# Optimization experiments

Measured on AMD Instinct MI355X. Metric: run time of the kernel, lower is better.

## Reference

```python
import math, functools
import jax, jax.numpy as jnp
from jax import lax
import numpy as np

D_MODEL = 1024
BATCH = 8
SEQ = 2048
DEPTH = 2
DEC_BATCH = 128
DEC_SEQ = 1
PAST_LEN = 16384

N_META = 16
M_INNER = D_MODEL
M_HEADDIM = 64
M_HEADS = M_INNER // M_HEADDIM
M_GROUPS = 4
M_HPG = M_HEADS // M_GROUPS
M_STATE = 128
M_CONV = 4
M_CONV_DIM = M_INNER + 2 * M_GROUPS * M_STATE
M_CHUNK = 128
H_KDIM = 128
H_HEADS = D_MODEL // H_KDIM
H_VDIM = 128
H_WIDTH = H_HEADS * H_KDIM
H_VWIDTH = H_HEADS * H_VDIM
H_CHUNK = 32
R_HEADS = 4
R_KDIM = D_MODEL // R_HEADS
R_VDIM = 2 * R_KDIM
R_QK = R_HEADS * R_KDIM
R_V = R_HEADS * R_VDIM
R_CHUNK = 128
ROPE_BASE = 10000.0
D_FF = ((8 * D_MODEL // 3 + 255) // 256) * 256
DN_ALPHA = (2 * DEPTH) ** 0.25
DN_BETA = (8 * DEPTH) ** -0.25
IN_SPLITS = (M_INNER, M_CONV_DIM, M_HEADS, H_WIDTH, H_WIDTH, H_VWIDTH, H_VWIDTH,
             R_QK, R_QK, R_V, R_V, 3 * D_MODEL)
IN_DIM = sum(IN_SPLITS)


def layer_norm(x, g, b, eps=1e-5):
    xf = x.astype(jnp.float32)
    mu = jnp.mean(xf, axis=-1, keepdims=True)
    var = jnp.mean(jnp.square(xf - mu), axis=-1, keepdims=True)
    return ((xf - mu) * lax.rsqrt(var + eps)).astype(x.dtype) * g + b


def rms_norm(x, eps=1e-6):
    xf = x.astype(jnp.float32)
    return (xf * lax.rsqrt(jnp.mean(jnp.square(xf), axis=-1, keepdims=True) + eps)).astype(x.dtype)


def causal_mask(t):
    return jnp.tril(jnp.ones((t, t), dtype=bool))


def run_chunks(step, state, xs, head_len, chunk):
    bsz, total = xs[0].shape[0], xs[0].shape[1]
    outs = []
    if head_len > 0:
        state, o = step(state, tuple(a[:, :head_len] for a in xs))
        outs.append(o)
    rest = tuple(a[:, head_len:] for a in xs)
    rest_len = total - head_len
    if rest_len <= chunk:
        state, o = step(state, rest)
        outs.append(o)
    else:
        n = rest_len // chunk
        blocks = tuple(jnp.moveaxis(a.reshape((bsz, n, chunk) + a.shape[2:]), 1, 0) for a in rest)
        state, o = lax.scan(step, state, blocks)
        outs.append(jnp.moveaxis(o, 0, 1).reshape((bsz, rest_len) + o.shape[3:]))
    y = outs[0] if len(outs) == 1 else jnp.concatenate(outs, axis=1)
    return state, y


def rotary(x, positions):
    half = x.shape[-1] // 2
    inv_freq = 1.0 / (ROPE_BASE ** jnp.linspace(0.0, 1.0, half, dtype=jnp.float32))
    ang = positions[:, None] * inv_freq[None, :]
    cos = jnp.cos(ang)[None, :, None, :]
    sin = jnp.sin(ang)[None, :, None, :]
    x1 = x[..., :half].astype(jnp.float32)
    x2 = x[..., half:].astype(jnp.float32)
    return jnp.concatenate([x1 * cos - x2 * sin, x2 * cos + x1 * sin], axis=-1).astype(x.dtype)


def ssd_step(A, state, inp):
    x, dt, Bm, Cm = inp
    T = x.shape[1]
    cum = jnp.cumsum(dt * A, axis=1)
    mask = causal_mask(T)[None, :, :, None, None]
    decay = jnp.exp(jnp.where(mask, cum[:, :, None] - cum[:, None, :], -jnp.inf))
    cb = jnp.einsum('btgn,bsgn->btsg', Cm, Bm)
    w = cb[..., None] * decay * dt[:, None]
    y = jnp.einsum('btsgh,bsghp->btghp', w, x)
    y = y + jnp.einsum('btgn,bghpn->btghp', Cm, state) * jnp.exp(cum)[..., None]
    tail = jnp.exp(cum[:, -1:] - cum) * dt
    new_state = state * jnp.exp(cum[:, -1])[..., None, None] + jnp.einsum('bsgh,bsghp,bsgn->bghpn', tail, x, Bm)
    return new_state.astype(state.dtype), y.astype(x.dtype)


def mamba_branch(z, xbc, dt_raw, conv_buf, ssm_state, p, head_len):
    b, L = xbc.shape[0], xbc.shape[1]
    xpad = jnp.concatenate([conv_buf, xbc], axis=1)
    acc = p['conv_b']
    for k in range(M_CONV):
        acc = acc + xpad[:, k:k + L] * p['conv_w'][k]
    new_buf = xpad[:, -(M_CONV - 1):]
    xbc = jax.nn.silu(acc)
    xs = xbc[..., :M_INNER].reshape(b, L, M_GROUPS, M_HPG, M_HEADDIM)
    Bm = xbc[..., M_INNER:M_INNER + M_GROUPS * M_STATE].reshape(b, L, M_GROUPS, M_STATE)
    Cm = xbc[..., M_INNER + M_GROUPS * M_STATE:].reshape(b, L, M_GROUPS, M_STATE)
    dt = jax.nn.softplus((dt_raw + p['dt_bias']).astype(jnp.float32)).reshape(b, L, M_GROUPS, M_HPG)
    A = -jnp.exp(p['a_log'].astype(jnp.float32)).reshape(M_GROUPS, M_HPG)
    state = ssm_state.reshape(b, M_GROUPS, M_HPG, M_HEADDIM, M_STATE)
    state, y = run_chunks(functools.partial(ssd_step, A), state, (xs, dt, Bm, Cm), head_len, M_CHUNK)
    y = y + p['d_skip'].reshape(M_GROUPS, M_HPG)[..., None] * xs
    y = y.reshape(b, L, M_INNER) * jax.nn.silu(z)
    y = rms_norm(y.reshape(b, L, M_GROUPS, M_INNER // M_GROUPS)).reshape(b, L, M_INNER) * p['m_norm_w']
    return y, new_buf, state.reshape(b, M_HEADS, M_HEADDIM, M_STATE)


def hgrn_step(state, inp):
    q, logf, k, v = inp
    T = q.shape[1]
    cum = jnp.cumsum(logf, axis=1)
    mask = causal_mask(T)[None, :, :, None, None]
    decay = jnp.exp(jnp.where(mask, cum[:, :, None] - cum[:, None, :], -jnp.inf))
    scores = jnp.einsum('bthk,bshk,btshk->btsh', q, k, decay)
    o = jnp.einsum('btsh,bshv->bthv', scores, v)
    o = o + jnp.einsum('bthk,bhkv->bthv', q * jnp.exp(cum), state)
    new_state = state * jnp.exp(cum[:, -1])[..., None] + jnp.einsum('bshk,bshv->bhkv', k * jnp.exp(cum[:, -1:] - cum), v)
    return new_state.astype(state.dtype), o.astype(q.dtype)


def hgrn_branch(q, f_raw, i_in, g, state, lb, p, head_len):
    b, L = q.shape[0], q.shape[1]
    q = q.reshape(b, L, H_HEADS, H_KDIM) * (H_KDIM ** -0.5)
    fz = f_raw.astype(jnp.float32).reshape(b, L, H_HEADS, H_KDIM)
    lbh = lb.astype(jnp.float32).reshape(H_HEADS, H_KDIM)
    logf = jnp.logaddexp(jnp.log(lbh), jnp.log1p(-lbh) + jax.nn.log_sigmoid(fz))
    k = ((1.0 - lbh) * jax.nn.sigmoid(-fz)).astype(q.dtype)
    v = i_in.reshape(b, L, H_HEADS, H_VDIM)
    state, o = run_chunks(hgrn_step, state, (q, logf, k, v), head_len, H_CHUNK)
    o = rms_norm(o).reshape(b, L, H_VWIDTH) * p['h_norm_w'] * jax.nn.sigmoid(g)
    return o, state


def ret_step(log_gamma, state, inp):
    q, k, v = inp
    T = q.shape[1]
    t = jnp.arange(T, dtype=jnp.float32)
    diff = (t[:, None] - t[None, :])[..., None] * log_gamma
    decay = jnp.exp(jnp.where(causal_mask(T)[..., None], diff, -jnp.inf))
    scores = jnp.einsum('bthk,bshk->bhts', q, k) * jnp.transpose(decay, (2, 0, 1))[None]
    o = jnp.einsum('bhts,bshv->bthv', scores, v)
    o = o + jnp.einsum('bthk,bhkv->bthv', q, state) * jnp.exp((t + 1.0)[:, None] * log_gamma)[None, :, :, None]
    k_dec = k * jnp.exp((T - 1.0 - t)[:, None] * log_gamma)[None, :, :, None]
    new_state = state * jnp.exp(T * log_gamma)[:, None, None] + jnp.einsum('bshk,bshv->bhkv', k_dec, v)
    return new_state.astype(state.dtype), o.astype(q.dtype)


def retention_branch(q, k, v, g, state, positions, head_len):
    b, L = q.shape[0], q.shape[1]
    q = rotary(q.reshape(b, L, R_HEADS, R_KDIM), positions)
    k = rotary(k.reshape(b, L, R_HEADS, R_KDIM), positions) * (R_KDIM ** -0.5)
    v = v.reshape(b, L, R_HEADS, R_VDIM)
    log_gamma = jnp.log(1.0 - jnp.exp2(-5.0 - jnp.arange(R_HEADS, dtype=jnp.float32)))
    state, o = run_chunks(functools.partial(ret_step, log_gamma), state, (q, k, v), head_len, R_CHUNK)
    o = rms_norm(o).reshape(b, L, R_V) * jax.nn.silu(g)
    return o, state


def trunk_layer(x, conv_buf, ssm_state, hgrn_state, ret_state, positions, head_len, lb, p):
    proj = x @ p['w_in']
    offsets = np.cumsum(IN_SPLITS)[:-1].tolist()
    (m_z, m_xbc, m_dt, h_q, h_f, h_i, h_g, r_q, r_k, r_v, r_g, gates) = jnp.split(proj, offsets, axis=-1)
    y_m, new_conv, new_ssm = mamba_branch(m_z, m_xbc, m_dt, conv_buf, ssm_state, p, head_len)
    y_h, new_hgrn = hgrn_branch(h_q, h_f, h_i, h_g, hgrn_state, lb, p, head_len)
    y_r, new_ret = retention_branch(r_q, r_k, r_v, r_g, ret_state, positions, head_len)
    g_m, g_h, g_r = jnp.split(jax.nn.sigmoid(gates), 3, axis=-1)
    mixed = g_m * (y_m @ p['w_br_m']) + g_h * (y_h @ p['w_br_h']) + g_r * (y_r @ p['w_br_r'])
    x = layer_norm(DN_ALPHA * x + mixed @ p['w_out'], p['ln1_g'], p['ln1_b'])
    hg, hu = jnp.split(x @ p['w_ffn_in'], 2, axis=-1)
    x = layer_norm(DN_ALPHA * x + (jax.nn.silu(hg) * hu) @ p['w_ffn_out'], p['ln2_g'], p['ln2_b'])
    return x, new_conv, new_ssm, new_hgrn, new_ret


def setup_inputs(seed: int = 0) -> dict:
    key = jax.random.key(seed)
    ks = jax.random.split(key, 32)

    def nrm(k, shape, scale=1.0):
        return jax.random.normal(k, shape, jnp.float32) * scale

    dt0 = jnp.exp(jax.random.uniform(ks[10], (DEPTH, M_HEADS), jnp.float32, math.log(1e-3), math.log(1e-1)))
    return {
        "x_prompt": nrm(ks[0], (BATCH, SEQ, D_MODEL)),
        "x_sample": nrm(ks[1], (DEC_BATCH, DEC_SEQ, D_MODEL)),
        "state_ssm": nrm(ks[2], (DEPTH, DEC_BATCH, M_HEADS, M_HEADDIM, M_STATE), 0.3),
        "state_conv": nrm(ks[3], (DEPTH, DEC_BATCH, M_CONV - 1, M_CONV_DIM)),
        "state_hgrn": nrm(ks[4], (DEPTH, DEC_BATCH, H_HEADS, H_KDIM, H_VDIM), 0.3),
        "state_ret": nrm(ks[5], (DEPTH, DEC_BATCH, R_HEADS, R_KDIM, R_VDIM), 0.3),
        "meta_tokens": nrm(ks[6], (N_META, D_MODEL)),
        "ln_in_g": 1.0 + nrm(ks[7], (D_MODEL,), 0.02),
        "ln_in_b": nrm(ks[8], (D_MODEL,), 0.02),
        "w_in": nrm(ks[9], (DEPTH, D_MODEL, IN_DIM), D_MODEL ** -0.5),
        "conv_w": nrm(ks[11], (DEPTH, M_CONV, M_CONV_DIM), M_CONV ** -0.5),
        "conv_b": nrm(ks[12], (DEPTH, M_CONV_DIM), 0.02),
        "dt_bias": dt0 + jnp.log(-jnp.expm1(-dt0)),
        "a_log": jnp.log(jax.random.uniform(ks[13], (DEPTH, M_HEADS), jnp.float32, 1.0, 16.0)),
        "d_skip": 1.0 + nrm(ks[14], (DEPTH, M_HEADS), 0.1),
        "m_norm_w": 1.0 + nrm(ks[15], (DEPTH, M_INNER), 0.02),
        "hgrn_lb_logits": nrm(ks[16], (DEPTH, H_WIDTH)),
        "h_norm_w": 1.0 + nrm(ks[17], (DEPTH, H_VWIDTH), 0.02),
        "w_br_m": nrm(ks[18], (DEPTH, M_INNER, D_MODEL), DN_BETA * M_INNER ** -0.5),
        "w_br_h": nrm(ks[19], (DEPTH, H_VWIDTH, D_MODEL), DN_BETA * H_VWIDTH ** -0.5),
        "w_br_r": nrm(ks[20], (DEPTH, R_V, D_MODEL), DN_BETA * R_V ** -0.5),
        "w_out": nrm(ks[21], (DEPTH, D_MODEL, D_MODEL), DN_BETA * D_MODEL ** -0.5),
        "ln1_g": 1.0 + nrm(ks[22], (DEPTH, D_MODEL), 0.02),
        "ln1_b": nrm(ks[23], (DEPTH, D_MODEL), 0.02),
        "w_ffn_in": nrm(ks[24], (DEPTH, D_MODEL, 2 * D_FF), DN_BETA * D_MODEL ** -0.5),
        "w_ffn_out": nrm(ks[25], (DEPTH, D_FF, D_MODEL), DN_BETA * D_FF ** -0.5),
# ... rest of the reference not shown
```

## Files before the change

kernel.hip:

```cpp
#ifndef EMU
#include <hip/hip_runtime.h>
#include <cstdio>
#include <cstdint>
#define DEV __device__ __forceinline__
#define HD __host__ __device__ __forceinline__
#else
#include "emu.h"
#endif

#ifndef CFG_BATCH
#define CFG_BATCH 8
#define CFG_SEQ 2048
#define CFG_DEC 128
#endif
constexpr int D = 1024, NB = CFG_BATCH, SEQ = CFG_SEQ, SB = CFG_DEC, DEPTH = 2, NMETA = 16, PAST = 16384;
constexpr int RP = NB * SEQ, ROW_META = RP, ROW_SMP = RP + NMETA, R_USED = RP + NMETA + SB, R = ((R_USED + 255) / 256) * 256;
constexpr int NCH = SEQ / 32;
constexpr int NCI = NB * NCH + 1;
constexpr int IN_DIM = 16400, PW = 16384, PWP = PW + 128, N1 = 16640;
constexpr int C_Z = 0, C_X = 1024, C_B = 2048, C_C = 2560, C_HQ = 3072, C_HF = 4096, C_HI = 5120, C_HG = 6144, C_RQ = 7168, C_RK = 8192, C_RV = 9216, C_RG = 11264, C_GATE = 13312;
constexpr int DFF = 2816;
constexpr float LN_EPS = 1e-5f, RMS_EPS = 1e-6f, DN_ALPHA = 1.41421356237f;
constexpr int ROPE_ROWS = SEQ + NMETA + 1;
constexpr size_t O_YP = 0, O_YS = O_YP + (size_t)RP * D, O_SSMP = O_YS + (size_t)SB * D, SZ_SSMP = (size_t)NB * 16 * 64 * 128, O_CONVP = O_SSMP + DEPTH * SZ_SSMP, SZ_CONVP = (size_t)NB * 3 * 2048,
// ... 324 lines not shown
    DEV void operator()(const f32x4 (&acc)[2][2][4][2], const Unit& u, int wr, int wc, int fr, int fq) const {
        const int row0 = u.pm * 256 + wr * 64 + fr;
        if (u.pn < PW / 256) {
            const int col0 = u.pn * 256 + wc * 32 + 8 * fq;
#pragma unroll
            for (int ai = 0; ai < 2; ++ai)
#pragma unroll
                for (int m = 0; m < 4; ++m) { bf16_t* rowp = P + (size_t)(row0 + ai * 128 + m * 16) * PWP + col0;
#pragma unroll
                    for (int bj = 0; bj < 2; ++bj) { const f32x4 v0 = acc[ai][bj][m][0], v1 = acc[ai][bj][m][1]; u32x4 w; w.x = pk2(v0[0], v0[1]); w.y = pk2(v0[2], v0[3]); w.z = pk2(v1[0], v1[1]); w.w = pk2(v1[2], v1[3]);
                        *(u32x4*)(rowp + bj * 128) = w; } }
        } else if (wc == 0 && fq < 2) {
#pragma unroll
            for (int ai = 0; ai < 2; ++ai)
#pragma unroll
                for (int m = 0; m < 4; ++m) { float* rowp = DT + (size_t)(row0 + ai * 128 + m * 16) * 16 + 8 * fq; *(f32x4*)rowp = acc[ai][0][m][0]; *(f32x4*)(rowp + 4) = acc[ai][0][m][1]; }
        }
    }
};
template <int MODE> struct EpiBranch {
    static constexpr bool PERM = true, AFTER_DRAIN = false;
    const bf16_t* GATE; float* MIX; bf16_t* MIXB;
    DEV void operator()(const f32x4 (&acc)[2][2][4][2], const Unit& u, int wr, int wc, int fr, int fq) const {
        const int row0 = u.pm * 256 + wr * 64 + fr, col0 = u.pn * 256 + wc * 32 + 8 * fq;
#pragma unroll
        for (int ai = 0; ai < 2; ++ai)
#pragma unroll
            for (int m = 0; m < 4; ++m) { const size_t row = (size_t)(row0 + ai * 128 + m * 16);
#pragma unroll
                for (int bj = 0; bj < 2; ++bj) { const int c = col0 + bj * 128; float g[8]; unpack8(*(const u32x4*)(GATE + row * PWP + c), g);
                    f32x4 v0 = acc[ai][bj][m][0], v1 = acc[ai][bj][m][1];
#pragma unroll
                    for (int i = 0; i < 4; ++i) { v0[i] *= sigm(g[i]); v1[i] *= sigm(g[4 + i]); }
                    float* mp = MIX + row * D + c;
                    if (MODE >= 1) { v0 += *(const f32x4*)mp; v1 += *(const f32x4*)(mp + 4); }
                    if (MODE <= 1) { *(f32x4*)mp = v0; *(f32x4*)(mp + 4) = v1; }
                    else { u32x4 w; w.x = pk2(v0[0], v0[1]); w.y = pk2(v0[2], v0[3]); w.z = pk2(v1[0], v1[1]); w.w = pk2(v1[2], v1[3]); *(u32x4*)(MIXB + row * D + c) = w; } }
                EPI_FENCE(); }
    }
};
struct EpiResid {
    static constexpr bool PERM = true, AFTER_DRAIN = false;
    const float* XIN; float* OUT;
    DEV void operator()(const f32x4 (&acc)[2][2][4][2], const Unit& u, int wr, int wc, int fr, int fq) const {
        const int row0 = u.pm * 256 + wr * 64 + fr, col0 = u.pn * 256 + wc * 32 + 8 * fq;
#pragma unroll
        for (int ai = 0; ai < 2; ++ai)
#pragma unroll
            for (int m = 0; m < 4; ++m) { const size_t off = (size_t)(row0 + ai * 128 + m * 16) * D + col0;
#pragma unroll
                for (int bj = 0; bj < 2; ++bj) { const f32x4 x0 = *(const f32x4*)(XIN + off + bj * 128), x1 = *(const f32x4*)(XIN + off + bj * 128 + 4);
                    *(f32x4*)(OUT + off + bj * 128) = x0 * DN_ALPHA + acc[ai][bj][m][0]; *(f32x4*)(OUT + off + bj * 128 + 4) = x1 * DN_ALPHA + acc[ai][bj][m][1]; }
                EPI_FENCE(); }
    }
};
struct EpiSwiGLU {
    static constexpr bool PERM = true, AFTER_DRAIN = false;
    bf16_t* H;
    DEV void operator()(const f32x4 (&acc)[2][2][4][2], const Unit& u, int wr, int wc, int fr, int fq) const {
        const int row0 = u.pm * 256 + wr * 64 + fr, col0 = u.pn * 128 + wc * 32 + 8 * fq;
#pragma unroll
        for (int ai = 0; ai < 2; ++ai)
#pragma unroll
            for (int m = 0; m < 4; ++m) { const f32x4 g0 = acc[ai][0][m][0], g1 = acc[ai][0][m][1], u0 = acc[ai][1][m][0], u1 = acc[ai][1][m][1]; u32x4 w;
                w.x = pk2(silu(g0[0]) * u0[0], silu(g0[1]) * u0[1]); w.y = pk2(silu(g0[2]) * u0[2], silu(g0[3]) * u0[3]); w.z = pk2(silu(g1[0]) * u1[0], silu(g1[1]) * u1[1]); w.w = pk2(silu(g1[2]) * u1[2], silu(g1[3]) * u1[3]);
                *(u32x4*)(H + (size_t)(row0 + ai * 128 + m * 16) * DFF + col0) = w; }
    }
};

constexpr int NXR = NMETA + SB, NXB = (NXR + 15) / 16;
template <class F> DEV void skinny_gemm(const bf16_t* A, int K, int nunits, int vcu, int G, const F& f, unsigned char* lds) {
    constexpr int NPA = (NXR * 32 + 511) / 512;
    const int tid = TID_OPAQUE(), lane = tid & 63, w = uniform(tid >> 6), quad = lane >> 4, l15 = lane & 15;
    bf16_t* As = (bf16_t*)lds; bf16_t* Bs = (bf16_t*)(lds + NXR * 264 * 2);
    const bool own = 16 * w < NXR && w < 8, ext = NXB > 8 && w < 2;
    const int nkc = K / 256;
    for (int u = vcu; u < nunits; u += G) {
        f32x4 acc[4], acc8[2];
#pragma unroll
        for (int cb = 0; cb < 4; ++cb) acc[cb] = (f32x4){0.f, 0.f, 0.f, 0.f};
        acc8[0] = acc8[1] = (f32x4){0.f, 0.f, 0.f, 0.f};
        u32x4 ra[NPA], rb[4]; const bf16_t* pbs[4];
#pragma unroll
        for (int j = 0; j < 4; ++j) { const int id = tid + 512 * j, br = id >> 5; pbs[j] = f.brow(u, br >> 4) + (size_t)(br & 15) * K + 8 * (id & 31); }
#define SK_FETCH(kc) do { _Pragma("unroll") for (int j = 0; j < NPA; ++j) { const int id = tid + 512 * j, row = id >> 5; if (row < NXR) ra[j] = *(const u32x4*)(A + (size_t)row * K + 256 * (kc) + 8 * (id & 31)); } \
// ... 10 lines not shown
#pragma unroll
                    for (int cb = 0; cb < 4; ++cb) { bfr[cb] = frag(Bs, 264, 16 * cb + l15, 32 * kk + 8 * quad); acc[cb] = mfma16(bfr[cb], a, acc[cb]); }
                    if (ext) { const bf16x8 a8 = frag(As, 264, 128 + l15, 32 * kk + 8 * quad); acc8[0] = mfma16(w == 0 ? bfr[0] : bfr[1], a8, acc8[0]); acc8[1] = mfma16(w == 0 ? bfr[2] : bfr[3], a8, acc8[1]); } } }
            lds_barrier();
            if (kc + 1 < nkc) SK_STORE();
            lds_barrier();
        }
#undef SK_FETCH
#undef SK_STORE
        if (own && 16 * w + l15 < NXR) { f.epi(u, RP + 16 * w + l15, quad, 0, acc[0], acc[2]); f.epi(u, RP + 16 * w + l15, quad, 1, acc[1], acc[3]); }
        if (ext && 128 + l15 < NXR) f.epi(u, RP + 128 + l15, quad, w, acc8[0], acc8[1]);
    }
}
DEV void dt_gemm(const bf16_t* A, const bf16_t* Wdt, float* DT, int vcu, int G) {
    const int tid = TID_OPAQUE(), lane = tid & 63, w = uniform(tid >> 6), quad = lane >> 4, l15 = lane & 15;
    if (w >= 4) return;
    for (int u = vcu; u < RP / 64; u += G) { const int row = 64 * u + 16 * w + l15; const bf16_t* pa = A + (size_t)row * 1024 + 8 * quad; const bf16_t* pb = Wdt + (size_t)l15 * 1024 + 8 * quad; f32x4 acc = {0.f, 0.f, 0.f, 0.f};
#pragma unroll 8
        for (int kk = 0; kk < 32; ++kk) acc = mfma16(*(const bf16x8*)(pb + 32 * kk), *(const bf16x8*)(pa + 32 * kk), acc);
        *(f32x4*)(DT + (size_t)row * 16 + 4 * quad) = acc; }
}
struct SkProj {
    const bf16_t* W; bf16_t* P; float* DT;
    DEV const bf16_t* brow(int u, int cb) const { return W + (size_t)(u < 256 ? 64 * u + 16 * cb : PW) * 1024; }
    DEV void epi(int u, int row, int quad, int cb, f32x4 va, f32x4 vb) const {
        if (u < 256) { bf16_t* p = P + (size_t)row * PWP + 64 * u + 16 * cb + 4 * quad; *(u32x2*)p = pk4(va); *(u32x2*)(p + 32) = pk4(vb); }
        else if (cb == 0) *(f32x4*)(DT + (size_t)row * 16 + 4 * quad) = va; }
};
template <int MODE> struct SkBranch {
    const bf16_t* W; int K; const bf16_t* GATE; float* MIX; bf16_t* MIXB;
    DEV const bf16_t* brow(int u, int cb) const { return W + (size_t)(64 * u + 16 * cb) * K; }
    DEV void one(int row, int c, f32x4 v) const { const u32x2 gw = *(const u32x2*)(GATE + (size_t)row * PWP + c);
        v[0] *= sigm(u2f(gw.x << 16)); v[1] *= sigm(u2f(gw.x & 0xffff0000u)); v[2] *= sigm(u2f(gw.y << 16)); v[3] *= sigm(u2f(gw.y & 0xffff0000u));
        float* mp = MIX + (size_t)row * D + c; if (MODE >= 1) v += *(const f32x4*)mp; if (MODE <= 1) *(f32x4*)mp = v; else *(u32x2*)(MIXB + (size_t)row * D + c) = pk4(v); }
    DEV void epi(int u, int row, int quad, int cb, f32x4 va, f32x4 vb) const { one(row, 64 * u + 16 * cb + 4 * quad, va); one(row, 64 * u + 16 * cb + 32 + 4 * quad, vb); }
};
struct SkResid { const bf16_t* W; int K; const float* XIN; float* OUT;
    DEV const bf16_t* brow(int u, int cb) const { return W + (size_t)(64 * u + 16 * cb) * K; }
    DEV void epi(int u, int row, int quad, int cb, f32x4 va, f32x4 vb) const { const size_t o = (size_t)row * D + 64 * u + 16 * cb + 4 * quad;
        *(f32x4*)(OUT + o) = *(const f32x4*)(XIN + o) * DN_ALPHA + va; *(f32x4*)(OUT + o + 32) = *(const f32x4*)(XIN + o + 32) * DN_ALPHA + vb; }
};
struct SkSwiGLU { const bf16_t* W; bf16_t* H;
    DEV const bf16_t* brow(int u, int cb) const { const int oc = 32 * u + 16 * (cb & 1); return W + (size_t)(256 * (oc / 128) + (oc % 128) + 128 * (cb >> 1)) * 1024; }
    DEV void epi(int u, int row, int quad, int cb, f32x4 g, f32x4 uu) const { f32x4 o; o[0] = silu(g[0]) * uu[0]; o[1] = silu(g[1]) * uu[1]; o[2] = silu(g[2]) * uu[2]; o[3] = silu(g[3]) * uu[3];
        *(u32x2*)(H + (size_t)row * DFF + 32 * u + 16 * cb + 4 * quad) = pk4(o); }
};
struct Frame {
    unsigned char* lds; int tid, lane, wave, vcu, G;
    const float* const* in; float* out; unsigned char* ws; unsigned* ctl;
};
enum { I_XP = 0, I_XS, I_SSM, I_CONV, I_HGRN, I_RET, I_META, I_LNG, I_LNB, I_WIN, I_CONVW, I_CONVB, I_DTB, I_ALOG, I_DSKIP, I_MNW, I_LBL, I_HNW, I_WBM, I_WBH, I_WBR, I_WOUT, I_LN1G, I_LN1B, I_WFI, I_WFO, I_LN2G, I_LN2B };

DEV void transpose_item(const float* W, int Nsrc, int K, bf16_t* WT, int kb, int n0, int sc0, int nvalid, float* scr, int lane) {
    const int k0 = 64 * kb;
    float v[32];
#pragma unroll
    for (int i = 0; i < 32; ++i) { const int kk = 2 * i + (lane >> 5), nn = lane & 31; v[i] = nn < nvalid ? W[(size_t)(k0 + kk) * Nsrc + sc0 + nn] : 0.f; }
#pragma unroll
    for (int i = 0; i < 32; ++i) scr[(2 * i + (lane >> 5)) * 33 + (lane & 31)] = v[i];
    wave_sync();
    const int c = lane & 7;
#pragma unroll
    for (int j = 0; j < 4; ++j) { const int n = (lane >> 3) + 8 * j; const float* s = scr + (8 * c) * 33 + n;
        u32x4 o; o.x = pk2(s[0 * 33], s[1 * 33]); o.y = pk2(s[2 * 33], s[3 * 33]); o.z = pk2(s[4 * 33], s[5 * 33]); o.w = pk2(s[6 * 33], s[7 * 33]);
        *(u32x4*)(WT + (size_t)(n0 + n) * K + k0 + 8 * c) = o; }
    wave_sync();
}
DEV void ln_row(const float* src, const float* g, const float* b, float* dst32, bf16_t* dstbf, int lane) {
    f32x4 v[4]; float s = 0.f;
#pragma unroll
    for (int j = 0; j < 4; ++j) { v[j] = ((const f32x4*)src)[lane + 64 * j]; s += (v[j][0] + v[j][1]) + (v[j][2] + v[j][3]); }
    const float mean = wave_sum(s) * (1.f / D); float q = 0.f;
#pragma unroll
    for (int j = 0; j < 4; ++j) { v[j] = v[j] - mean; q += (v[j][0] * v[j][0] + v[j][1] * v[j][1]) + (v[j][2] * v[j][2] + v[j][3] * v[j][3]); }
    const float rstd = 1.f / sqrtf(wave_sum(q) * (1.f / D) + LN_EPS);
#pragma unroll
    for (int j = 0; j < 4; ++j) { const f32x4 gg = ((const f32x4*)g)[lane + 64 * j], bb = ((const f32x4*)b)[lane + 64 * j]; const f32x4 o = v[j] * rstd * gg + bb;
        if (dst32) ((f32x4*)dst32)[lane + 64 * j] = o;
        if (dstbf) { u32x2 w; w.x = pk2(o[0], o[1]); w.y = pk2(o[2], o[3]); ((u32x2*)dstbf)[lane + 64 * j] = w; } }
}
DEV void p0_prologue(const Frame& F) {
    float* scr = (float*)(F.lds + F.wave * 16384);
    const int gw = F.vcu * 8 + F.wave, NGW = F.G * 8;
    constexpr int I_W1 = 16 * (N1 / 32), I_SQ = 16 * 32, I_R = 32 * 32, I_FI = 16 * (2 * DFF / 32), I_FO = (DFF / 64) * 32, I_LAYER = I_W1 + 3 * I_SQ + I_R + I_FI + I_FO;
    for (int it = gw; it < DEPTH * I_LAYER; it += NGW) {
        const int l = it / I_LAYER; int r = it % I_LAYER;
        if (r < I_W1) { const int nb = r % (N1 / 32), kb = r / (N1 / 32), n0 = 32 * nb; int sc0 = n0, nv = 32; if (n0 >= 3072 && n0 < PW) sc0 = n0 + 16; else if (n0 == PW) { sc0 = 3072; nv = 16; } else if (n0 > PW) { sc0 = 0; nv = 0; }
            transpose_item(F.in[I_WIN] + (size_t)l * 1024 * IN_DIM, IN_DIM, 1024, (bf16_t*)(F.ws + WS_W1T + l * SZ_W1T), kb, n0, sc0, nv, scr, F.lane); continue; } r -= I_W1;
        if (r < I_SQ) { transpose_item(F.in[I_WBM] + (size_t)l * 1024 * 1024, 1024, 1024, (bf16_t*)(F.ws + WS_WMT + l * SZ_WSQ), r / 32, 32 * (r % 32), 32 * (r % 32), 32, scr, F.lane); continue; } r -= I_SQ;
        if (r < I_SQ) { transpose_item(F.in[I_WBH] + (size_t)l * 1024 * 1024, 1024, 1024, (bf16_t*)(F.ws + WS_WHT + l * SZ_WSQ), r / 32, 32 * (r % 32), 32 * (r % 32), 32, scr, F.lane); continue; } r -= I_SQ;
        if (r < I_R) { transpose_item(F.in[I_WBR] + (size_t)l * 2048 * 1024, 1024, 2048, (bf16_t*)(F.ws + WS_WRT + l * SZ_WRT), r / 32, 32 * (r % 32), 32 * (r % 32), 32, scr, F.lane); continue; } r -= I_R;
        if (r < I_SQ) { transpose_item(F.in[I_WOUT] + (size_t)l * 1024 * 1024, 1024, 1024, (bf16_t*)(F.ws + WS_WOT + l * SZ_WSQ), r / 32, 32 * (r % 32), 32 * (r % 32), 32, scr, F.lane); continue; } r -= I_SQ;
        if (r < I_FI) { const int nb = r % (2 * DFF / 32), kb = r / (2 * DFF / 32), n0 = 32 * nb, tile = n0 / 256, within = n0 % 256; const int sc0 = within < 128 ? 128 * tile + within : DFF + 128 * tile + (within - 128);
            transpose_item(F.in[I_WFI] + (size_t)l * 1024 * 2 * DFF, 2 * DFF, 1024, (bf16_t*)(F.ws + WS_WFIT + l * SZ_WFIT), kb, n0, sc0, 32, scr, F.lane); continue; } r -= I_FI;
        transpose_item(F.in[I_WFO] + (size_t)l * DFF * 1024, 1024, DFF, (bf16_t*)(F.ws + WS_WFOT + l * SZ_WFOT), r / 32, 32 * (r % 32), 32 * (r % 32), 32, scr, F.lane);
    }
    float* X = (float*)(F.ws + WS_X); bf16_t* XN = (bf16_t*)(F.ws + WS_XN);
    for (int r = gw; r < R; r += NGW) {
        if (r >= R_USED) { for (int j = 0; j < 4; ++j) { ((f32x4*)(X + (size_t)r * D))[F.lane + 64 * j] = (f32x4){0.f, 0.f, 0.f, 0.f}; ((u32x2*)(XN + (size_t)r * D))[F.lane + 64 * j] = (u32x2){0u, 0u}; } continue; }
        const float* src = r < RP ? F.in[I_XP] + (size_t)r * D : (r < ROW_SMP ? F.in[I_META] + (size_t)(r - ROW_META) * D : F.in[I_XS] + (size_t)(r - ROW_SMP) * D);
        ln_row(src, F.in[I_LNG], F.in[I_LNB], X + (size_t)r * D, XN + (size_t)r * D, F.lane);
    }
    float* rope = (float*)(F.ws + WS_ROPE);
    for (int i = F.vcu * 512 + F.tid; i < ROPE_ROWS * 128; i += F.G * 512) { const int p = i >> 7, f = i & 127; const float pos = (float)(p < SEQ + NMETA ? p : PAST);
        const float inv = 1.0f / powf(10000.0f, (float)f * (1.0f / 127.0f)); const float ang = pos * inv; rope[p * 256 + f] = cosf(ang); rope[p * 256 + 128 + f] = sinf(ang); }
    float* LB = (float*)(F.ws + WS_LB);
    for (int i = F.vcu * 512 + F.tid; i < 1024; i += F.G * 512) { LB[i] = 0.f; LB[1024 + i] = 1.f / (1.f + expf(F.in[I_LBL][i] - F.in[I_LBL][1024 + i])); }
}

DEV void ln_pass(const Frame& F, const float* g, const float* b, bool last) {
    const int gw = F.vcu * 8 + F.wave, NGW = F.G * 8; const float* XPRE = (const float*)(F.ws + WS_XPRE); float* X = (float*)(F.ws + WS_X); bf16_t* XN = (bf16_t*)(F.ws + WS_XN);
    for (int r = gw; r < R_USED; r += NGW) {
        if (!last) ln_row(XPRE + (size_t)r * D, g, b, X + (size_t)r * D, XN + (size_t)r * D, F.lane);
        else if (r < RP) ln_row(XPRE + (size_t)r * D, g, b, F.out + O_YP + (size_t)r * D, nullptr, F.lane);
        else if (r >= ROW_SMP) ln_row(XPRE + (size_t)r * D, g, b, F.out + O_YS + (size_t)(r - ROW_SMP) * D, nullptr, F.lane);
    }
}
struct Mix {
    unsigned char* ws; float* out; const float* const* in; int l;
    DEV bf16_t* PROJ() const { return (bf16_t*)(ws + WS_PROJ); }  DEV const float* DT() const { return (const float*)(ws + WS_DT); }
    DEV bf16_t* YM() const { return (bf16_t*)(ws + WS_YM); }  DEV bf16_t* YH() const { return (bf16_t*)(ws + WS_YH); }  DEV bf16_t* YR() const { return (bf16_t*)(ws + WS_YR); }
    DEV float* SSQM() const { return (float*)(ws + WS_SSQM); }  DEV float* SSQH() const { return (float*)(ws + WS_SSQH); }  DEV float* SSQR() const { return (float*)(ws + WS_SSQR); }
    DEV const float* rope() const { return (const float*)(ws + WS_ROPE); }  DEV const float* lb() const { return (const float*)(ws + WS_LB) + l * 1024; }
    DEV const float* conv_w() const { return in[I_CONVW] + (size_t)l * 4 * 2048; }  DEV const float* conv_b() const { return in[I_CONVB] + (size_t)l * 2048; }
    DEV const float* dt_bias() const { return in[I_DTB] + l * 16; }  DEV const float* a_log() const { return in[I_ALOG] + l * 16; }  DEV const float* d_skip() const { return in[I_DSKIP] + l * 16; }
    DEV const float* ssm_in() const { return in[I_SSM] + l * SZ_SSMS; }  DEV const float* conv_in() const { return in[I_CONV] + l * SZ_CONVS; }  DEV const float* hgrn_in() const { return in[I_HGRN] + l * SZ_HGS; }  DEV const float* ret_in() const { return in[I_RET] + l * SZ_RETS; }
    DEV float* ssm_p() const { return out + O_SSMP + l * SZ_SSMP; }  DEV float* conv_p() const { return out + O_CONVP + l * SZ_CONVP; }  DEV float* hgrn_p() const { return out + O_HGP + l * SZ_HGP; }  DEV float* ret_p() const { return out + O_RETP + l * SZ_RETP; }
    DEV float* ssm_s() const { return out + O_SSMS + l * SZ_SSMS; }  DEV float* conv_s() const { return out + O_CONVS + l * SZ_CONVS; }  DEV float* hgrn_s() const { return out + O_HGS + l * SZ_HGS; }  DEV float* ret_s() const { return out + O_RETS + l * SZ_RETS; }
    DEV bf16_t* XC() const { return (bf16_t*)(ws + WS_XC); }  DEV bf16_t* BC() const { return (bf16_t*)(ws + WS_BC); }  DEV bf16_t* CC() const { return (bf16_t*)(ws + WS_CC); }  DEV bf16_t* XW() const { return (bf16_t*)(ws + WS_XW); }
    DEV float* HDEC() const { return (float*)(ws + WS_HDEC); }  DEV float* ECUM() const { return (float*)(ws + WS_ECUM); }  DEV float* MDEC() const { return (float*)(ws + WS_MDEC); }
};
DEV void chunk_geo(int b, int c, int& row0, int& nv, int& pos0) { if (c == 0) { row0 = ROW_META; nv = NMETA; pos0 = 0; } else { row0 = b * SEQ + (c - 1) * 32; nv = 32; pos0 = NMETA + (c - 1) * 32; } }
DEV void ci_geo(int ci, int& b, int& row0, int& nv, int& pos0) { if (ci == NB * NCH) { b = 0; row0 = ROW_META; nv = NMETA; pos0 = 0; } else { b = ci / NCH; const int cc = ci % NCH; row0 = b * SEQ + cc * 32; nv = 32; pos0 = NMETA + cc * 32; } }
DEV int ci_of(int b, int c) { return c == 0 ? NB * NCH : b * NCH + (c - 1); }
DEV float log_gamma(int h) { return log1pf(-exp2f(-5.0f - (float)h)); }

struct RetRaw { u32x4 q1, q2, k1, k2, v[4]; f32x4 c0, c1, s0, s1; };
DEV void retA_fetch(const Mix& M, int h, int ci, int tid, RetRaw& r) {
    int b, row0, nv, pos0; ci_geo(ci, b, row0, nv, pos0); (void)b; const int srow = tid >> 4, sseg = tid & 15; const u32x4 z = {0u, 0u, 0u, 0u};
    r.q1 = r.q2 = r.k1 = r.k2 = z; r.c0 = r.c1 = r.s0 = r.s1 = (f32x4){0.f, 0.f, 0.f, 0.f};
    if (srow < nv) { const bf16_t* pr = M.PROJ() + (size_t)(row0 + srow) * PWP; const float* rp = M.rope() + (size_t)(pos0 + srow) * 256 + 8 * sseg;
        r.c0 = *(const f32x4*)rp; r.c1 = *(const f32x4*)(rp + 4); r.s0 = *(const f32x4*)(rp + 128); r.s1 = *(const f32x4*)(rp + 132);
        r.q1 = *(const u32x4*)(pr + C_RQ + 256 * h + 8 * sseg); r.q2 = *(const u32x4*)(pr + C_RQ + 256 * h + 128 + 8 * sseg); r.k1 = *(const u32x4*)(pr + C_RK + 256 * h + 8 * sseg); r.k2 = *(const u32x4*)(pr + C_RK + 256 * h + 128 + 8 * sseg); }
#pragma unroll
    for (int j = 0; j < 4; ++j) { const int id = tid + 512 * j, row = id >> 6, seg = id & 63; r.v[j] = row < nv ? *(const u32x4*)(M.PROJ() + (size_t)(row0 + row) * PWP + C_RV + 512 * h + 8 * seg) : z; }
}
// ... 510 lines not shown
DEV void mix_init(Mix& M, const Frame& P, int l) { M.ws = P.ws; M.out = P.out; M.in = P.in; M.l = l; }
DEV void run_phases(Frame& F, int lo, int hi
#ifndef EMU
    , const XcdBarrier& bar
#endif
) {
#ifndef PHASE_MASK
#define PHASE_MASK 0x7ff
#endif
#define IN(k) (lo <= (k) && (k) < hi)
#define PM(b) ((PHASE_MASK >> (b)) & 1)
#ifndef EMU
#define SEAM(k) do { if (IN(k) && IN((k) + 1)) xcd_barrier(bar); } while (0)
#else
#define SEAM(k) do { } while (0)
#endif
#ifndef EMU
#define PH Frame P = F; { int t_ = F.tid; asm volatile("" : "+v"(t_)); P.tid = t_; P.lane = t_ & 63; P.wave = __builtin_amdgcn_readfirstlane(t_ >> 6); unsigned char* w_ = F.ws; asm volatile("" : "+s"(w_)); P.ws = w_; P.ctl = (unsigned*)(w_ + WS_CTL); \
    const float* const* i_ = F.in; asm volatile("" : "+s"(i_)); P.in = i_; float* o_ = F.out; asm volatile("" : "+s"(o_)); P.out = o_; } unsigned char* const ws = P.ws; (void)ws
#else
#define PH Frame P = F; unsigned char* const ws = P.ws; (void)ws
#endif
#define WSP(T, off) ((T*)(ws + (off)))
#ifndef EMU
#define REPEAT(n) _Pragma("unroll 1") for (int rep_ = 0; rep_ < (n); (void)((++rep_ < (n)) ? (xcd_barrier(bar), 0) : 0))
#else
#define REPEAT(n)
#endif
    if (PM(0) && IN(0)) REPEAT(REP_P0) { PH; p0_prologue(P); } SEAM(0);
    for (int l = 0; l < DEPTH; ++l) {
        const int base = 1 + PPL * l;
        if (PM(1) && IN(base + 0)) REPEAT(REP_G1) {
            PH; pg8::Gemm g{WSP(bf16_t, WS_XN), (const bf16_t*)(ws + WS_W1T + l * SZ_W1T), RP, PW, 1024}; pg8::StaticOrder S; S.init(RP, PW, P.G, BID()); EpiProj E{WSP(bf16_t, WS_PROJ), WSP(float, WS_DT)};
            pg8::gemm_phase<EpiProj, pg8::StaticOrder, false, true>((PG8_LAS unsigned char*)P.lds, g, S, E);
            { SkProj f{(const bf16_t*)(ws + WS_W1T + l * SZ_W1T), WSP(bf16_t, WS_PROJ), WSP(float, WS_DT)}; skinny_gemm(WSP(bf16_t, WS_XN) + (size_t)RP * 1024, 1024, 257, P.G - 1 - P.vcu, P.G, f, P.lds);
              dt_gemm(WSP(bf16_t, WS_XN), (const bf16_t*)(ws + WS_W1T + l * SZ_W1T) + (size_t)PW * 1024, WSP(float, WS_DT), P.vcu, P.G); }
        } SEAM(base + 0);
        if (PM(2) && IN(base + 1)) REPEAT(REP_MIX) { PH; Mix M; mix_init(M, P, l); mixerA_phase(P, M); } SEAM(base + 1);
        if (PM(3) && IN(base + 2)) REPEAT(REP_MIXB) { PH; Mix M; mix_init(M, P, l); mixerB_phase(P, M, P.ctl + CW_QUEUE + 64 * l); } SEAM(base + 2);

        if (PM(4) && IN(base + 3)) REPEAT(REP_NORM) { PH; Mix M; mix_init(M, P, l); norm_pass(P, M, P.in[I_MNW] + l * 1024, P.in[I_HNW] + l * 1024); } SEAM(base + 3);
        if (PM(5) && IN(base + 4)) REPEAT(REP_BR) {
            { PH; pg8::StaticOrder S; S.init(RP, 1024, P.G, BID()); pg8::Gemm g{WSP(bf16_t, WS_YM), (const bf16_t*)(ws + WS_WMT + l * SZ_WSQ), RP, 1024, 1024}; EpiBranch<0> E{WSP(bf16_t, WS_PROJ) + C_GATE, WSP(float, WS_MIX), WSP(bf16_t, WS_MIXB)};
              pg8::gemm_phase<EpiBranch<0>, pg8::StaticOrder, true, true>((PG8_LAS unsigned char*)P.lds, g, S, E);
              SkBranch<0> f{(const bf16_t*)(ws + WS_WMT + l * SZ_WSQ), 1024, WSP(bf16_t, WS_PROJ) + C_GATE, WSP(float, WS_MIX), WSP(bf16_t, WS_MIXB)}; skinny_gemm(WSP(bf16_t, WS_YM) + (size_t)RP * 1024, 1024, 16, P.G - 1 - P.vcu, P.G, f, P.lds); }
            { PH; pg8::StaticOrder S; S.init(RP, 1024, P.G, BID()); pg8::Gemm g{WSP(bf16_t, WS_YH), (const bf16_t*)(ws + WS_WHT + l * SZ_WSQ), RP, 1024, 1024}; EpiBranch<1> E{WSP(bf16_t, WS_PROJ) + C_GATE + 1024, WSP(float, WS_MIX), WSP(bf16_t, WS_MIXB)};
              pg8::gemm_phase<EpiBranch<1>, pg8::StaticOrder, true, true>((PG8_LAS unsigned char*)P.lds, g, S, E);
              SkBranch<1> f{(const bf16_t*)(ws + WS_WHT + l * SZ_WSQ), 1024, WSP(bf16_t, WS_PROJ) + C_GATE + 1024, WSP(float, WS_MIX), WSP(bf16_t, WS_MIXB)}; skinny_gemm(WSP(bf16_t, WS_YH) + (size_t)RP * 1024, 1024, 16, P.G - 1 - P.vcu, P.G, f, P.lds); }
            { PH; pg8::StaticOrder S; S.init(RP, 1024, P.G, BID()); pg8::Gemm g{WSP(bf16_t, WS_YR), (const bf16_t*)(ws + WS_WRT + l * SZ_WRT), RP, 1024, 2048}; EpiBranch<2> E{WSP(bf16_t, WS_PROJ) + C_GATE + 2048, WSP(float, WS_MIX), WSP(bf16_t, WS_MIXB)};
              pg8::gemm_phase<EpiBranch<2>, pg8::StaticOrder, true, true>((PG8_LAS unsigned char*)P.lds, g, S, E);
              SkBranch<2> f{(const bf16_t*)(ws + WS_WRT + l * SZ_WRT), 2048, WSP(bf16_t, WS_PROJ) + C_GATE + 2048, WSP(float, WS_MIX), WSP(bf16_t, WS_MIXB)}; skinny_gemm(WSP(bf16_t, WS_YR) + (size_t)RP * 2048, 2048, 16, P.G - 1 - P.vcu, P.G, f, P.lds); }
        } SEAM(base + 4);
        if (PM(6) && IN(base + 5)) REPEAT(REP_WO) {
            PH; pg8::Gemm g{WSP(bf16_t, WS_MIXB), (const bf16_t*)(ws + WS_WOT + l * SZ_WSQ), RP, 1024, 1024}; pg8::StaticOrder S; S.init(RP, 1024, P.G, BID()); EpiResid E{WSP(float, WS_X), WSP(float, WS_XPRE)};
            pg8::gemm_phase<EpiResid, pg8::StaticOrder, true, true>((PG8_LAS unsigned char*)P.lds, g, S, E);
            { SkResid f{(const bf16_t*)(ws + WS_WOT + l * SZ_WSQ), 1024, WSP(float, WS_X), WSP(float, WS_XPRE)}; skinny_gemm(WSP(bf16_t, WS_MIXB) + (size_t)RP * 1024, 1024, 16, P.G - 1 - P.vcu, P.G, f, P.lds); }
        } SEAM(base + 5);
        if (PM(7) && IN(base + 6)) REPEAT(REP_LN1) { PH; ln_pass(P, P.in[I_LN1G] + l * 1024, P.in[I_LN1B] + l * 1024, false); } SEAM(base + 6);
        if (PM(8) && IN(base + 7)) REPEAT(REP_FI) {
            PH; pg8::Gemm g{WSP(bf16_t, WS_XN), (const bf16_t*)(ws + WS_WFIT + l * SZ_WFIT), RP, 2 * DFF, 1024}; pg8::StaticOrder S; S.init(RP, 2 * DFF, P.G, BID()); EpiSwiGLU E{WSP(bf16_t, WS_HB)};
            pg8::gemm_phase<EpiSwiGLU, pg8::StaticOrder, true, true>((PG8_LAS unsigned char*)P.lds, g, S, E);
            { SkSwiGLU f{(const bf16_t*)(ws + WS_WFIT + l * SZ_WFIT), WSP(bf16_t, WS_HB)}; skinny_gemm(WSP(bf16_t, WS_XN) + (size_t)RP * 1024, 1024, DFF / 32, P.G - 1 - P.vcu, P.G, f, P.lds); }
        } SEAM(base + 7);
        if (PM(9) && IN(base + 8)) REPEAT(REP_FO) {
            PH; pg8::Gemm g{WSP(bf16_t, WS_HB), (const bf16_t*)(ws + WS_WFOT + l * SZ_WFOT), RP, 1024, DFF}; pg8::StaticOrder S; S.init(RP, 1024, P.G, BID()); EpiResid E{WSP(float, WS_X), WSP(float, WS_XPRE)};
            pg8::gemm_phase<EpiResid, pg8::StaticOrder, true, true>((PG8_LAS unsigned char*)P.lds, g, S, E);
            { SkResid f{(const bf16_t*)(ws + WS_WFOT + l * SZ_WFOT), DFF, WSP(float, WS_X), WSP(float, WS_XPRE)}; skinny_gemm(WSP(bf16_t, WS_HB) + (size_t)RP * DFF, DFF, 16, P.G - 1 - P.vcu, P.G, f, P.lds); }
        } SEAM(base + 8);
        if (PM(10) && IN(base + 9)) REPEAT(REP_LN2) { PH; ln_pass(P, P.in[I_LN2G] + l * 1024, P.in[I_LN2B] + l * 1024, l == DEPTH - 1); } SEAM(base + 9);
    }
#undef PH
#undef WSP
#undef IN
#undef SEAM
}

#ifndef EMU
__global__ void __launch_bounds__(512, 2) hybrid_fwd(Args args) {
    extern __shared__ __attribute__((aligned(16))) unsigned char lds[];
    Frame F;
    F.lds = lds; F.tid = threadIdx.x; F.lane = F.tid & 63; F.wave = __builtin_amdgcn_readfirstlane(F.tid >> 6);
    F.G = gridDim.x; { const int bx = blockIdx.x; F.vcu = (F.G % 8 == 0) ? (bx % 8) * (F.G / 8) + bx / 8 : bx; }
    F.in = (const float* const*)__builtin_amdgcn_kernarg_segment_ptr();
    F.out = args.out; F.ws = args.ws; F.ctl = (unsigned*)(args.ws + WS_CTL);
    for (int u = F.tid; u < (LDS_BYTES - LDSCTL_OFF) / 4; u += 512) ((unsigned*)(lds + LDSCTL_OFF))[u] = 0u;
    __syncthreads();
    XcdBarrier bar; bar.bar = F.ctl + CW_BAR; bar.x = 0; bar.st = nullptr;
    if (MK_N_LAUNCHES == 1) bar = xcd_barrier_post(F.ctl + CW_BAR, (volatile LAS unsigned*)(lds + LDSCTL_OFF));
    run_phases(F, args.ph_lo, args.ph_hi, bar);
}

extern "C" void kernel_launch(void* const* d_in, const int* in_sizes, int n_in, void* d_out, int out_size, void* d_ws, size_t ws_size, hipStream_t stream) {
    static int grid = 0;
    if (grid == 0) {
        if (n_in != 28 || (size_t)out_size != O_END || ws_size < WS_END) { fprintf(stderr, "kernel_launch: unexpected shapes (n_in %d, out %d, ws %zu; need 28, %zu, >= %zu); nothing launched\n", n_in, out_size, ws_size, (size_t)O_END, (size_t)WS_END); grid = -1; return; }
        int dev = 0, cus = 0, per_cu = 0;
        if (hipGetDevice(&dev) != hipSuccess || hipDeviceGetAttribute(&cus, hipDeviceAttributeMultiprocessorCount, dev) != hipSuccess) { grid = -1; return; }
        if (hipFuncSetAttribute((const void*)hybrid_fwd, hipFuncAttributeMaxDynamicSharedMemorySize, LDS_BYTES) != hipSuccess) { fprintf(stderr, "kernel_launch: hipFuncSetAttribute failed\n"); grid = -1; return; }
        if (hipOccupancyMaxActiveBlocksPerMultiprocessor(&per_cu, (const void*)hybrid_fwd, 512, LDS_BYTES) != hipSuccess || per_cu < 1) fprintf(stderr, "kernel_launch: occupancy query reports %d\n", per_cu);
        (void)hipGetLastError();
// ... 12 lines not shown
```

Baseline: 4.128 ms.

## Drop fp32 residual and mix buffers, use bf16 copies; interleave skinny and main projection

The fp32 residual stream X is no longer written. The residual epilogues now read the bf16 normalised stream XN, and the branch-mix accumulation is kept in bf16 MIXB instead of fp32 MIX. Both changes cut global memory traffic in the output-projection, FFN-out and branch epilogues. The first projection also alternates by block parity whether the skinny/dt GEMMs or the main GEMM run first, so the phases overlap across blocks. Accuracy risk: the residual and the partial-sum accumulation across branches are now rounded to bf16.

```diff
diff --git a/kernel.hip b/kernel.hip
--- a/kernel.hip
+++ b/kernel.hip
@@ -380,16 +380,15 @@
                     f32x4 v0 = acc[ai][bj][m][0], v1 = acc[ai][bj][m][1];
 #pragma unroll
                     for (int i = 0; i < 4; ++i) { v0[i] *= sigm(g[i]); v1[i] *= sigm(g[4 + i]); }
-                    float* mp = MIX + row * D + c;
-                    if (MODE >= 1) { v0 += *(const f32x4*)mp; v1 += *(const f32x4*)(mp + 4); }
-                    if (MODE <= 1) { *(f32x4*)mp = v0; *(f32x4*)(mp + 4) = v1; }
-                    else { u32x4 w; w.x = pk2(v0[0], v0[1]); w.y = pk2(v0[2], v0[3]); w.z = pk2(v1[0], v1[1]); w.w = pk2(v1[2], v1[3]); *(u32x4*)(MIXB + row * D + c) = w; } }
+                    bf16_t* mp = MIXB + row * D + c;
+                    if (MODE >= 1) { float pv[8]; unpack8(*(const u32x4*)mp, pv); v0 += (f32x4){pv[0], pv[1], pv[2], pv[3]}; v1 += (f32x4){pv[4], pv[5], pv[6], pv[7]}; }
+                    { u32x4 w; w.x = pk2(v0[0], v0[1]); w.y = pk2(v0[2], v0[3]); w.z = pk2(v1[0], v1[1]); w.w = pk2(v1[2], v1[3]); *(u32x4*)mp = w; } }
                 EPI_FENCE(); }
     }
 };
 struct EpiResid {
     static constexpr bool PERM = true, AFTER_DRAIN = false;
-    const float* XIN; float* OUT;
+    const bf16_t* XIN; float* OUT;
     DEV void operator()(const f32x4 (&acc)[2][2][4][2], const Unit& u, int wr, int wc, int fr, int fq) const {
         const int row0 = u.pm * 256 + wr * 64 + fr, col0 = u.pn * 256 + wc * 32 + 8 * fq;
 #pragma unroll
@@ -397,8 +396,8 @@
 #pragma unroll
             for (int m = 0; m < 4; ++m) { const size_t off = (size_t)(row0 + ai * 128 + m * 16) * D + col0;
 #pragma unroll
-                for (int bj = 0; bj < 2; ++bj) { const f32x4 x0 = *(const f32x4*)(XIN + off + bj * 128), x1 = *(const f32x4*)(XIN + off + bj * 128 + 4);
-                    *(f32x4*)(OUT + off + bj * 128) = x0 * DN_ALPHA + acc[ai][bj][m][0]; *(f32x4*)(OUT + off + bj * 128 + 4) = x1 * DN_ALPHA + acc[ai][bj][m][1]; }
+                for (int bj = 0; bj < 2; ++bj) { float xv[8]; unpack8(*(const u32x4*)(XIN + off + bj * 128), xv);
+                    *(f32x4*)(OUT + off + bj * 128) = (f32x4){xv[0], xv[1], xv[2], xv[3]} * DN_ALPHA + acc[ai][bj][m][0]; *(f32x4*)(OUT + off + bj * 128 + 4) = (f32x4){xv[4], xv[5], xv[6], xv[7]} * DN_ALPHA + acc[ai][bj][m][1]; }
                 EPI_FENCE(); }
     }
 };
@@ -475,13 +474,13 @@
     DEV const bf16_t* brow(int u, int cb) const { return W + (size_t)(64 * u + 16 * cb) * K; }
     DEV void one(int row, int c, f32x4 v) const { const u32x2 gw = *(const u32x2*)(GATE + (size_t)row * PWP + c);
         v[0] *= sigm(u2f(gw.x << 16)); v[1] *= sigm(u2f(gw.x & 0xffff0000u)); v[2] *= sigm(u2f(gw.y << 16)); v[3] *= sigm(u2f(gw.y & 0xffff0000u));
-        float* mp = MIX + (size_t)row * D + c; if (MODE >= 1) v += *(const f32x4*)mp; if (MODE <= 1) *(f32x4*)mp = v; else *(u32x2*)(MIXB + (size_t)row * D + c) = pk4(v); }
+        bf16_t* mp = MIXB + (size_t)row * D + c; if (MODE >= 1) { const u32x2 pw = *(const u32x2*)mp; v += (f32x4){u2f(pw.x << 16), u2f(pw.x & 0xffff0000u), u2f(pw.y << 16), u2f(pw.y & 0xffff0000u)}; } *(u32x2*)mp = pk4(v); }
     DEV void epi(int u, int row, int quad, int cb, f32x4 va, f32x4 vb) const { one(row, 64 * u + 16 * cb + 4 * quad, va); one(row, 64 * u + 16 * cb + 32 + 4 * quad, vb); }
 };
-struct SkResid { const bf16_t* W; int K; const float* XIN; float* OUT;
+struct SkResid { const bf16_t* W; int K; const bf16_t* XIN; float* OUT;
     DEV const bf16_t* brow(int u, int cb) const { return W + (size_t)(64 * u + 16 * cb) * K; }
-    DEV void epi(int u, int row, int quad, int cb, f32x4 va, f32x4 vb) const { const size_t o = (size_t)row * D + 64 * u + 16 * cb + 4 * quad;
-        *(f32x4*)(OUT + o) = *(const f32x4*)(XIN + o) * DN_ALPHA + va; *(f32x4*)(OUT + o + 32) = *(const f32x4*)(XIN + o + 32) * DN_ALPHA + vb; }
+    DEV void one(size_t o, f32x4 v) const { const u32x2 xw = *(const u32x2*)(XIN + o); *(f32x4*)(OUT + o) = (f32x4){u2f(xw.x << 16), u2f(xw.x & 0xffff0000u), u2f(xw.y << 16), u2f(xw.y & 0xffff0000u)} * DN_ALPHA + v; }
+    DEV void epi(int u, int row, int quad, int cb, f32x4 va, f32x4 vb) const { const size_t o = (size_t)row * D + 64 * u + 16 * cb + 4 * quad; one(o, va); one(o + 32, vb); }
 };
 struct SkSwiGLU { const bf16_t* W; bf16_t* H;
     DEV const bf16_t* brow(int u, int cb) const { const int oc = 32 * u + 16 * (cb & 1); return W + (size_t)(256 * (oc / 128) + (oc % 128) + 128 * (cb >> 1)) * 1024; }
@@ -538,11 +537,11 @@
             transpose_item(F.in[I_WFI] + (size_t)l * 1024 * 2 * DFF, 2 * DFF, 1024, (bf16_t*)(F.ws + WS_WFIT + l * SZ_WFIT), kb, n0, sc0, 32, scr, F.lane); continue; } r -= I_FI;
         transpose_item(F.in[I_WFO] + (size_t)l * DFF * 1024, 1024, DFF, (bf16_t*)(F.ws + WS_WFOT + l * SZ_WFOT), r / 32, 32 * (r % 32), 32 * (r % 32), 32, scr, F.lane);
     }
-    float* X = (float*)(F.ws + WS_X); bf16_t* XN = (bf16_t*)(F.ws + WS_XN);
+    bf16_t* XN = (bf16_t*)(F.ws + WS_XN);
     for (int r = gw; r < R; r += NGW) {
-        if (r >= R_USED) { for (int j = 0; j < 4; ++j) { ((f32x4*)(X + (size_t)r * D))[F.lane + 64 * j] = (f32x4){0.f, 0.f, 0.f, 0.f}; ((u32x2*)(XN + (size_t)r * D))[F.lane + 64 * j] = (u32x2){0u, 0u}; } continue; }
+        if (r >= R_USED) { for (int j = 0; j < 4; ++j) ((u32x2*)(XN + (size_t)r * D))[F.lane + 64 * j] = (u32x2){0u, 0u}; continue; }
         const float* src = r < RP ? F.in[I_XP] + (size_t)r * D : (r < ROW_SMP ? F.in[I_META] + (size_t)(r - ROW_META) * D : F.in[I_XS] + (size_t)(r - ROW_SMP) * D);
-        ln_row(src, F.in[I_LNG], F.in[I_LNB], X + (size_t)r * D, XN + (size_t)r * D, F.lane);
+        ln_row(src, F.in[I_LNG], F.in[I_LNB], nullptr, XN + (size_t)r * D, F.lane);
     }
     float* rope = (float*)(F.ws + WS_ROPE);
     for (int i = F.vcu * 512 + F.tid; i < ROPE_ROWS * 128; i += F.G * 512) { const int p = i >> 7, f = i & 127; const float pos = (float)(p < SEQ + NMETA ? p : PAST);
@@ -552,9 +551,9 @@
 }
 
 DEV void ln_pass(const Frame& F, const float* g, const float* b, bool last) {
-    const int gw = F.vcu * 8 + F.wave, NGW = F.G * 8; const float* XPRE = (const float*)(F.ws + WS_XPRE); float* X = (float*)(F.ws + WS_X); bf16_t* XN = (bf16_t*)(F.ws + WS_XN);
+    const int gw = F.vcu * 8 + F.wave, NGW = F.G * 8; const float* XPRE = (const float*)(F.ws + WS_XPRE); bf16_t* XN = (bf16_t*)(F.ws + WS_XN);
     for (int r = gw; r < R_USED; r += NGW) {
-        if (!last) ln_row(XPRE + (size_t)r * D, g, b, X + (size_t)r * D, XN + (size_t)r * D, F.lane);
+        if (!last) ln_row(XPRE + (size_t)r * D, g, b, nullptr, XN + (size_t)r * D, F.lane);
         else if (r < RP) ln_row(XPRE + (size_t)r * D, g, b, F.out + O_YP + (size_t)r * D, nullptr, F.lane);
         else if (r >= ROW_SMP) ln_row(XPRE + (size_t)r * D, g, b, F.out + O_YS + (size_t)(r - ROW_SMP) * D, nullptr, F.lane);
     }
@@ -1131,9 +1130,13 @@
         const int base = 1 + PPL * l;
         if (PM(1) && IN(base + 0)) REPEAT(REP_G1) {
             PH; pg8::Gemm g{WSP(bf16_t, WS_XN), (const bf16_t*)(ws + WS_W1T + l * SZ_W1T), RP, PW, 1024}; pg8::StaticOrder S; S.init(RP, PW, P.G, BID()); EpiProj E{WSP(bf16_t, WS_PROJ), WSP(float, WS_DT)};
-            pg8::gemm_phase<EpiProj, pg8::StaticOrder, false, true>((PG8_LAS unsigned char*)P.lds, g, S, E);
-            { SkProj f{(const bf16_t*)(ws + WS_W1T + l * SZ_W1T), WSP(bf16_t, WS_PROJ), WSP(float, WS_DT)}; skinny_gemm(WSP(bf16_t, WS_XN) + (size_t)RP * 1024, 1024, 257, P.G - 1 - P.vcu, P.G, f, P.lds);
-              dt_gemm(WSP(bf16_t, WS_XN), (const bf16_t*)(ws + WS_W1T + l * SZ_W1T) + (size_t)PW * 1024, WSP(float, WS_DT), P.vcu, P.G); }
+            const bool first = (BID() & 1) != 0;
+#pragma unroll 1
+            for (int pass = 0; pass < 2; ++pass) {
+                if ((pass == 0) == first) { SkProj f{(const bf16_t*)(ws + WS_W1T + l * SZ_W1T), WSP(bf16_t, WS_PROJ), WSP(float, WS_DT)}; skinny_gemm(WSP(bf16_t, WS_XN) + (size_t)RP * 1024, 1024, 257, P.G - 1 - P.vcu, P.G, f, P.lds);
+                    dt_gemm(WSP(bf16_t, WS_XN), (const bf16_t*)(ws + WS_W1T + l * SZ_W1T) + (size_t)PW * 1024, WSP(float, WS_DT), P.vcu, P.G); block_sync(); }
+                else pg8::gemm_phase<EpiProj, pg8::StaticOrder, false, true>((PG8_LAS unsigned char*)P.lds, g, S, E);
+            }
         } SEAM(base + 0);
         if (PM(2) && IN(base + 1)) REPEAT(REP_MIX) { PH; Mix M; mix_init(M, P, l); mixerA_phase(P, M); } SEAM(base + 1);
         if (PM(3) && IN(base + 2)) REPEAT(REP_MIXB) { PH; Mix M; mix_init(M, P, l); mixerB_phase(P, M, P.ctl + CW_QUEUE + 64 * l); } SEAM(base + 2);
@@ -1151,9 +1154,9 @@
               SkBranch<2> f{(const bf16_t*)(ws + WS_WRT + l * SZ_WRT), 2048, WSP(bf16_t, WS_PROJ) + C_GATE + 2048, WSP(float, WS_MIX), WSP(bf16_t, WS_MIXB)}; skinny_gemm(WSP(bf16_t, WS_YR) + (size_t)RP * 2048, 2048, 16, P.G - 1 - P.vcu, P.G, f, P.lds); }
         } SEAM(base + 4);
         if (PM(6) && IN(base + 5)) REPEAT(REP_WO) {
-            PH; pg8::Gemm g{WSP(bf16_t, WS_MIXB), (const bf16_t*)(ws + WS_WOT + l * SZ_WSQ), RP, 1024, 1024}; pg8::StaticOrder S; S.init(RP, 1024, P.G, BID()); EpiResid E{WSP(float, WS_X), WSP(float, WS_XPRE)};
+            PH; pg8::Gemm g{WSP(bf16_t, WS_MIXB), (const bf16_t*)(ws + WS_WOT + l * SZ_WSQ), RP, 1024, 1024}; pg8::StaticOrder S; S.init(RP, 1024, P.G, BID()); EpiResid E{WSP(bf16_t, WS_XN), WSP(float, WS_XPRE)};
             pg8::gemm_phase<EpiResid, pg8::StaticOrder, true, true>((PG8_LAS unsigned char*)P.lds, g, S, E);
-            { SkResid f{(const bf16_t*)(ws + WS_WOT + l * SZ_WSQ), 1024, WSP(float, WS_X), WSP(float, WS_XPRE)}; skinny_gemm(WSP(bf16_t, WS_MIXB) + (size_t)RP * 1024, 1024, 16, P.G - 1 - P.vcu, P.G, f, P.lds); }
+            { SkResid f{(const bf16_t*)(ws + WS_WOT + l * SZ_WSQ), 1024, WSP(bf16_t, WS_XN), WSP(float, WS_XPRE)}; skinny_gemm(WSP(bf16_t, WS_MIXB) + (size_t)RP * 1024, 1024, 16, P.G - 1 - P.vcu, P.G, f, P.lds); }
         } SEAM(base + 5);
         if (PM(7) && IN(base + 6)) REPEAT(REP_LN1) { PH; ln_pass(P, P.in[I_LN1G] + l * 1024, P.in[I_LN1B] + l * 1024, false); } SEAM(base + 6);
         if (PM(8) && IN(base + 7)) REPEAT(REP_FI) {
@@ -1162,9 +1165,9 @@
             { SkSwiGLU f{(const bf16_t*)(ws + WS_WFIT + l * SZ_WFIT), WSP(bf16_t, WS_HB)}; skinny_gemm(WSP(bf16_t, WS_XN) + (size_t)RP * 1024, 1024, DFF / 32, P.G - 1 - P.vcu, P.G, f, P.lds); }
         } SEAM(base + 7);
         if (PM(9) && IN(base + 8)) REPEAT(REP_FO) {
-            PH; pg8::Gemm g{WSP(bf16_t, WS_HB), (const bf16_t*)(ws + WS_WFOT + l * SZ_WFOT), RP, 1024, DFF}; pg8::StaticOrder S; S.init(RP, 1024, P.G, BID()); EpiResid E{WSP(float, WS_X), WSP(float, WS_XPRE)};
+            PH; pg8::Gemm g{WSP(bf16_t, WS_HB), (const bf16_t*)(ws + WS_WFOT + l * SZ_WFOT), RP, 1024, DFF}; pg8::StaticOrder S; S.init(RP, 1024, P.G, BID()); EpiResid E{WSP(bf16_t, WS_XN), WSP(float, WS_XPRE)};
             pg8::gemm_phase<EpiResid, pg8::StaticOrder, true, true>((PG8_LAS unsigned char*)P.lds, g, S, E);
-            { SkResid f{(const bf16_t*)(ws + WS_WFOT + l * SZ_WFOT), DFF, WSP(float, WS_X), WSP(float, WS_XPRE)}; skinny_gemm(WSP(bf16_t, WS_HB) + (size_t)RP * DFF, DFF, 16, P.G - 1 - P.vcu, P.G, f, P.lds); }
+            { SkResid f{(const bf16_t*)(ws + WS_WFOT + l * SZ_WFOT), DFF, WSP(bf16_t, WS_XN), WSP(float, WS_XPRE)}; skinny_gemm(WSP(bf16_t, WS_HB) + (size_t)RP * DFF, DFF, 16, P.G - 1 - P.vcu, P.G, f, P.lds); }
         } SEAM(base + 8);
         if (PM(10) && IN(base + 9)) REPEAT(REP_LN2) { PH; ln_pass(P, P.in[I_LN2G] + l * 1024, P.in[I_LN2B] + l * 1024, l == DEPTH - 1); } SEAM(base + 9);
     }
```

After: 3.896 ms. 1.06x faster.
